# Kernel tuning notes

Hardware: AMD Instinct MI355X
Metric: run time of the kernel (lower is better)

Reference implementation:

```python
import jax, jax.numpy as jnp
from jax import lax

D_MODEL = 1024
BATCH = 2
SEQ = 16384
DEPTH = 4

N_MIXERS = 2
HEAD_DIM = 64
NSA_HEADS = D_MODEL // HEAD_DIM
NSA_KV_GROUPS = 4
NSA_HEADS_PER_GROUP = NSA_HEADS // NSA_KV_GROUPS
CMP_BLOCK = 32
CMP_STRIDE = 16
CMP_HIDDEN = 256
SLC_BLOCK = 64
SLC_TOPK = 16
WINDOW = 512
Q_BLOCK = 128
N_BRANCHES = 3
NSA_Q_WIDTH = NSA_HEADS * HEAD_DIM
NSA_KV_WIDTH = NSA_KV_GROUPS * HEAD_DIM
NSA_PROJ = NSA_Q_WIDTH + 2 * N_BRANCHES * NSA_KV_WIDTH + N_BRANCHES * NSA_HEADS
ROPE_THETA = 500000.0
ROPE_DIM = HEAD_DIM // 4
RWKV_HEAD_SIZE = 64
RWKV_HEADS = D_MODEL // RWKV_HEAD_SIZE
DECAY_LORA = 64
AAA_LORA = 64
MV_LORA = 32
GATE_LORA = 160
D_FF = 4 * D_MODEL
N_NSA = (DEPTH + N_MIXERS - 1) // N_MIXERS
N_RWKV = DEPTH // N_MIXERS
N_VRES = max(N_RWKV - 1, 0)
NORM_EPS = 1e-5
GN_EPS = 64e-5
NEG_INF = -1e30
SEL_FORCE = 1e30


def rms_norm(x, g):
    xf = x.astype(jnp.float32)
    y = xf * lax.rsqrt(jnp.mean(xf * xf, axis=-1, keepdims=True) + NORM_EPS)
    return (y * g).astype(x.dtype)


def partial_rope(x, pos):
    half = ROPE_DIM // 2
    inv = ROPE_THETA ** (-jnp.arange(0, ROPE_DIM, 2, dtype=jnp.float32) / ROPE_DIM)
    ang = pos.astype(jnp.float32)[:, None] * inv[None, :]
    cos = jnp.cos(ang)[:, None, :]
    sin = jnp.sin(ang)[:, None, :]
    x1 = x[..., :half].astype(jnp.float32)
    x2 = x[..., half:ROPE_DIM].astype(jnp.float32)
    rot = jnp.concatenate([x1 * cos - x2 * sin, x2 * cos + x1 * sin], axis=-1)
    return jnp.concatenate([rot.astype(x.dtype), x[..., ROPE_DIM:]], axis=-1)


def compress_blocks(t, pe, w1, w2):
    B, S, G, dh = t.shape
    ratio = CMP_BLOCK // CMP_STRIDE
    n_chunks = S // CMP_STRIDE
    n_cmp = n_chunks - ratio + 1
    c = t.reshape(B, n_chunks, CMP_STRIDE, G, dh)
    blocks = jnp.concatenate([c[:, i:i + n_cmp] for i in range(ratio)], axis=2)
    blocks = blocks + pe[None, None, :, None, :]
    flat = jnp.moveaxis(blocks, 3, 2).reshape(B, n_cmp, G, CMP_BLOCK * dh)
    return jax.nn.gelu(flat @ w1) @ w2


def nsa_mixer(h, w_in, pe_k, w1_k, w2_k, pe_v, w1_v, w2_v, w_out):
    B, S, _ = h.shape
    G, Hg, dh = NSA_KV_GROUPS, NSA_HEADS_PER_GROUP, HEAD_DIM
    proj = h @ w_in
    q = proj[..., :NSA_Q_WIDTH].reshape(B, S, NSA_HEADS, dh)
    kv = [proj[..., NSA_Q_WIDTH + i * NSA_KV_WIDTH:NSA_Q_WIDTH + (i + 1) * NSA_KV_WIDTH].reshape(B, S, G, dh)
          for i in range(2 * N_BRANCHES)]
    k_cmp, v_cmp, k_slc, v_slc, k_win, v_win = kv
    gates = jax.nn.sigmoid(proj[..., NSA_Q_WIDTH + 2 * N_BRANCHES * NSA_KV_WIDTH:].astype(jnp.float32))
    gates = gates.reshape(B, S, G, Hg, N_BRANCHES)
    pos = jnp.arange(S)
    q = partial_rope(q, pos)
    k_cmp = partial_rope(k_cmp, pos)
    k_slc = partial_rope(k_slc, pos)
    k_win = partial_rope(k_win, pos)

    kc = compress_blocks(k_cmp, pe_k, w1_k, w2_k)
    vc = compress_blocks(v_cmp, pe_v, w1_v, w2_v)
    n_cmp = kc.shape[1]
    cmp_end = jnp.arange(n_cmp) * CMP_STRIDE + CMP_BLOCK - 1

    n_slc = S // SLC_BLOCK
    n_sel = min(SLC_TOPK, n_slc)
    ks_blocks = k_slc.reshape(B, n_slc, SLC_BLOCK, G, dh).transpose(0, 3, 1, 2, 4)
    vs_blocks = v_slc.reshape(B, n_slc, SLC_BLOCK, G, dh).transpose(0, 3, 1, 2, 4)
    ci = jnp.arange(n_cmp)[:, None]
    sj = jnp.arange(n_slc)[None, :]
    overlap = ((ci * CMP_STRIDE <= sj * SLC_BLOCK + SLC_BLOCK - 1)
               & (ci * CMP_STRIDE + CMP_BLOCK - 1 >= sj * SLC_BLOCK)).astype(jnp.float32)

    kw_pad = jnp.pad(k_win, ((0, 0), (WINDOW, 0), (0, 0), (0, 0)))
    vw_pad = jnp.pad(v_win, ((0, 0), (WINDOW, 0), (0, 0), (0, 0)))
    scale = HEAD_DIM ** -0.5
    b_idx = jnp.arange(B)[:, None, None, None]
    g_idx = jnp.arange(G)[None, :, None, None]
    blk = jnp.arange(n_slc)

    def query_block(bi):
        t0 = bi * Q_BLOCK
        tpos = t0 + jnp.arange(Q_BLOCK)
        qb = lax.dynamic_slice_in_dim(q, t0, Q_BLOCK, axis=1).reshape(B, Q_BLOCK, G, Hg, dh)
        gb = lax.dynamic_slice_in_dim(gates, t0, Q_BLOCK, axis=1)

        s_c = jnp.einsum('btghd,bngd->bghtn', qb, kc).astype(jnp.float32) * scale
        valid_c = cmp_end[None, :] <= tpos[:, None]
        p_c = jax.nn.softmax(jnp.where(valid_c, s_c, NEG_INF), axis=-1) * valid_c
        o_c = jnp.einsum('bghtn,bngd->btghd', p_c.astype(vc.dtype), vc)

        imp = jnp.einsum('bgtn,ns->bgts', p_c.sum(axis=2), overlap)
        cur = (tpos // SLC_BLOCK)[:, None]
        forced = (blk[None] == 0) | (blk[None] == cur) | (blk[None] == cur - 1)
        imp = jnp.where(forced, SEL_FORCE, jnp.where(blk[None] <= cur, imp, NEG_INF))
        _, idx = lax.top_k(imp, n_sel)
        k_sel = ks_blocks[b_idx, g_idx, idx]
        v_sel = vs_blocks[b_idx, g_idx, idx]
        s_s = jnp.einsum('btghd,bgtnkd->bghtnk', qb, k_sel).astype(jnp.float32) * scale
        kpos = idx[..., None] * SLC_BLOCK + jnp.arange(SLC_BLOCK)
        valid_s = (kpos <= tpos[None, None, :, None, None])[:, :, None]
        s_s = jnp.where(valid_s, s_s, NEG_INF).reshape(B, G, Hg, Q_BLOCK, n_sel * SLC_BLOCK)
        p_s = jax.nn.softmax(s_s, axis=-1).reshape(B, G, Hg, Q_BLOCK, n_sel, SLC_BLOCK)
        o_s = jnp.einsum('bghtnk,bgtnkd->btghd', p_s.astype(v_sel.dtype), v_sel)

        kw = lax.dynamic_slice_in_dim(kw_pad, t0, Q_BLOCK + WINDOW, axis=1)
        vw = lax.dynamic_slice_in_dim(vw_pad, t0, Q_BLOCK + WINDOW, axis=1)
        wpos = t0 - WINDOW + jnp.arange(Q_BLOCK + WINDOW)
        valid_w = ((wpos[None] <= tpos[:, None]) & (wpos[None] > tpos[:, None] - WINDOW)
                   & (wpos[None] >= 0))
        s_w = jnp.einsum('btghd,bkgd->bghtk', qb, kw).astype(jnp.float32) * scale
        p_w = jax.nn.softmax(jnp.where(valid_w, s_w, NEG_INF), axis=-1)
        o_w = jnp.einsum('bghtk,bkgd->btghd', p_w.astype(vw.dtype), vw)

        o = gb[..., 0:1] * o_c + gb[..., 1:2] * o_s + gb[..., 2:3] * o_w
        return o.reshape(B, Q_BLOCK, NSA_Q_WIDTH).astype(h.dtype)

    out = lax.map(query_block, jnp.arange(S // Q_BLOCK))
    out = jnp.moveaxis(out, 0, 1).reshape(B, S, NSA_Q_WIDTH)
    return out @ w_out


def rwkv7_mixer(h, v_first, x_mix, w_rkv, w0, w1, w2, a0, a1, a2, g1, g2,
                k_k, k_a, r_k, ln_w, ln_b, w_out, v_res):
    B, S, D = h.shape
    H, N = RWKV_HEADS, RWKV_HEAD_SIZE
    f32 = jnp.float32
    dx = jnp.pad(h, ((0, 0), (1, 0), (0, 0)))[:, :-1] - h
    xr, xw, xk, xv, xa, xg = (h + dx * x_mix[i] for i in range(6))
    r = xr @ w_rkv[0]
    k = xk @ w_rkv[1]
    v = xv @ w_rkv[2]
    w_log = -jax.nn.softplus(-(w0 + jnp.tanh(xw @ w1) @ w2).astype(f32)) - 0.5
    decay = jnp.exp(-jnp.exp(w_log))
    if v_res is None:
        v_first = v
    else:
        v0, v1, v2 = v_res
        v = v + (v_first - v) * jax.nn.sigmoid(v0 + (xv @ v1) @ v2)
    a = jax.nn.sigmoid((a0 + (xa @ a1) @ a2).astype(f32))
    g = jax.nn.sigmoid(xg @ g1) @ g2

    def heads(t):
        return t.astype(f32).reshape(B, S, H, N)

    kk = heads(k * k_k)
    kk = kk / jnp.maximum(jnp.sqrt(jnp.sum(kk * kk, axis=-1, keepdims=True)), 1e-12)
    kh = heads(k.astype(f32) * (1.0 + (a - 1.0) * k_a.astype(f32)))
    rh, vh, wh, ah = heads(r), heads(v), heads(decay), heads(a)

    def step(state, inp):
        r_t, w_t, k_t, v_t, kk_t, a_t = inp
        sa = jnp.einsum('bhij,bhj->bhi', state, -kk_t)
        state = (state * w_t[:, :, None, :] + sa[..., None] * (kk_t * a_t)[:, :, None, :]
                 + v_t[..., None] * k_t[:, :, None, :])
        return state, jnp.einsum('bhij,bhj->bhi', state, r_t)

    xs = tuple(jnp.moveaxis(t, 1, 0) for t in (rh, wh, kh, vh, kk, ah))
    _, ys = lax.scan(step, jnp.zeros((B, H, N, N), f32), xs)
    y = jnp.moveaxis(ys, 0, 1)
    mu = jnp.mean(y, axis=-1, keepdims=True)
    var = jnp.mean(jnp.square(y - mu), axis=-1, keepdims=True)
    yn = ((y - mu) * lax.rsqrt(var + GN_EPS)).reshape(B, S, D) * ln_w + ln_b
    bonus = jnp.sum(rh * kh * r_k.astype(f32).reshape(H, N), axis=-1, keepdims=True) * vh
    y = yn + bonus.reshape(B, S, D)
    return (y.astype(h.dtype) * g) @ w_out, v_first


def sq_relu_mlp(h, w1, w2):
    return jnp.square(jax.nn.relu(h @ w1)) @ w2


def setup_inputs(seed: int = 0) -> dict:
    key = jax.random.key(seed)
    ks = iter(jax.random.split(key, 64))
    f32 = jnp.float32

    def nrm(shape, scale):
        return jax.random.normal(next(ks), shape, f32) * scale

    D = D_MODEL
    return {
        "x": nrm((BATCH, SEQ, D), 1.0),
        "norm_mix": 1.0 + nrm((DEPTH, D), 0.02),
        "norm_mlp": 1.0 + nrm((DEPTH, D), 0.02),
        "norm_final": 1.0 + nrm((D,), 0.02),
        "mlp_w1": nrm((DEPTH, D, D_FF), D ** -0.5),
        "mlp_w2": nrm((DEPTH, D_FF, D), D_FF ** -0.5),
        "nsa_w_in": nrm((N_NSA, D, NSA_PROJ), D ** -0.5),
        "nsa_cmp_pe_k": nrm((N_NSA, CMP_BLOCK, HEAD_DIM), 0.1),
        "nsa_cmp_w1_k": nrm((N_NSA, CMP_BLOCK * HEAD_DIM, CMP_HIDDEN), (CMP_BLOCK * HEAD_DIM) ** -0.5),
        "nsa_cmp_w2_k": nrm((N_NSA, CMP_HIDDEN, HEAD_DIM), CMP_HIDDEN ** -0.5),
        "nsa_cmp_pe_v": nrm((N_NSA, CMP_BLOCK, HEAD_DIM), 0.1),
        "nsa_cmp_w1_v": nrm((N_NSA, CMP_BLOCK * HEAD_DIM, CMP_HIDDEN), (CMP_BLOCK * HEAD_DIM) ** -0.5),
        "nsa_cmp_w2_v": nrm((N_NSA, CMP_HIDDEN, HEAD_DIM), CMP_HIDDEN ** -0.5),
        "nsa_w_out": nrm((N_NSA, NSA_Q_WIDTH, D), NSA_Q_WIDTH ** -0.5),
        "rwkv_x_mix": jax.random.uniform(next(ks), (N_RWKV, 6, D), f32),
        "rwkv_w_rkv": nrm((N_RWKV, 3, D, D), D ** -0.5),
        "rwkv_w0": jax.random.uniform(next(ks), (N_RWKV, D), f32, minval=-6.5, maxval=-1.5),
        "rwkv_w1": nrm((N_RWKV, D, DECAY_LORA), D ** -0.5),
        "rwkv_w2": nrm((N_RWKV, DECAY_LORA, D), 0.1 * DECAY_LORA ** -0.5),
        "rwkv_a0": nrm((N_RWKV, D), 0.1),
# ... rest of the reference not shown
```

## Files before the change

### kernel.hip

```cpp
#include <hip/hip_runtime.h>
#include <hip/hip_cooperative_groups.h>
#include <cstdio>
#include <cstdint>
namespace cg = cooperative_groups;

#define LAS __attribute__((address_space(3)))
typedef unsigned short bf16_t;
typedef short bf16x8 __attribute__((ext_vector_type(8)));
typedef float f32x4 __attribute__((ext_vector_type(4)));
typedef float f32x2 __attribute__((ext_vector_type(2)));
typedef unsigned u32x4 __attribute__((ext_vector_type(4)));
typedef unsigned u32x2 __attribute__((ext_vector_type(2)));
typedef _Float16 h16;
typedef _Float16 h16x2 __attribute__((ext_vector_type(2)));

constexpr int S = 16384, NB = 2, M = NB * S, D = 1024, FF = 4096;
constexpr int NWAVES = 8, NTHREADS = 512;
constexpr int LDS_BYTES = 147456;
constexpr size_t MiB = 1u << 20;
constexpr size_t WS_W = 0;
constexpr size_t W_MLP1 = 0, W_MLP2 = 8 * MiB;
constexpr size_t W_NSA_IN = 16 * MiB, W_NSA_V = 21 * MiB, W_NSA_O = 22 * MiB, W_C1K = 24 * MiB, W_C1V = 25 * MiB, W_C2K = 26 * MiB, W_C2V = 26 * MiB + 256 * 1024, W_CBIAS = 26 * MiB + 512 * 1024;
constexpr size_t W_RW_IN = 16 * MiB, W_RW_W2 = 31 * MiB, W_RW_A2 = 31 * MiB + 256 * 1024, W_RW_V2 = 31 * MiB + 512 * 1024, W_RW_G2 = 31 * MiB + 768 * 1024, W_RW_O = 33 * MiB;
constexpr size_t WS_ROPE = 36 * MiB;
constexpr size_t WS_VF = 40 * MiB;
constexpr size_t ACT = 104 * MiB;
constexpr size_t A_HN = ACT;
constexpr size_t A_Q = ACT + 65 * MiB;
constexpr size_t A_KF = ACT + 129 * MiB;
constexpr size_t A_VF = ACT + 194 * MiB;
constexpr size_t A_GATES = ACT + 226 * MiB;
constexpr size_t A_CHK = ACT + 233 * MiB, A_CHV = ACT + 237 * MiB, A_KC = ACT + 241 * MiB, A_VC = ACT + 242 * MiB;
constexpr size_t A_HID = ACT + 65 * MiB;
constexpr size_t A_R = ACT + 65 * MiB, A_K = ACT + 129 * MiB, A_V2 = ACT + 193 * MiB, A_A = ACT + 257 * MiB, A_LH = ACT + 321 * MiB;
constexpr size_t WS_NEED = ACT + 370 * MiB;

__device__ __forceinline__ int lane_id() { return (int)__builtin_amdgcn_mbcnt_hi(~0u, __builtin_amdgcn_mbcnt_lo(~0u, 0u)); }
__device__ __forceinline__ unsigned cvt_pk_bf16(float lo, float hi) { unsigned r; asm volatile("v_cvt_pk_bf16_f32 %0, %1, %2" : "=v"(r) : "v"(lo), "v"(hi)); return r; }
__device__ __forceinline__ unsigned pk_h16(float lo, float hi) { h16x2 v; v.x = (h16)lo; v.y = (h16)hi; return __builtin_bit_cast(unsigned, v); }
__device__ __forceinline__ float bf2f(bf16_t b) { return __uint_as_float(((unsigned)b) << 16); }
__device__ __forceinline__ float wave_sum(float v) {
#pragma unroll
    for (int o = 1; o < 64; o <<= 1) v += __shfl_xor(v, o);
    return v;
}
__device__ __forceinline__ float sigmoidf_(float x) { return 1.0f / (1.0f + __expf(-x)); }
__device__ __forceinline__ float tanhf_(float x) { float e = __expf(-2.0f * fabsf(x)); float t = (1.0f - e) / (1.0f + e); return x < 0.f ? -t : t; }

namespace pg8 {
constexpr int BM = 256, BK = 64, HALF = 128, HTB = HALF * BK * 2, STAGE_BYTES = 8 * HTB, NXCD = 8, WGM = 8;
__host__ __device__ __forceinline__ int lds_byte(int r, int c) { const int st = (r >> 4) * 2 + (c >> 5), rr = r & 15, cc = c & 31, ob = rr * 64 + cc * 2; return st * 1024 + (ob ^ (((ob >> 9) & 1) << 5)); }
__host__ __device__ __forceinline__ void stage_rc(int b, int& R, int& C) { const int st = b / 1024, sb = b % 1024, swz = sb ^ (((sb >> 9) & 1) << 5); R = (st >> 1) * 16 + swz / 64; C = (st & 1) * 32 + (swz % 64) / 2; }
__host__ __device__ __forceinline__ int perm32(int rho) { const int n = rho >> 4, i = rho & 15; return 8 * (i >> 2) + 4 * n + (i & 3); }
struct Unit { int pm, pn; };
struct Gemm { const bf16_t* A; const bf16_t* Bt; int M, N, K, lda, ldb, amode; };
struct StaticOrder {
    int nM, nN, nwg, G, c;
    __device__ void init(int M_, int N_, int G_, int c_) { nM = M_ / BM; nN = N_ / BM; nwg = nM * nN; G = G_; c = c_; }
    __device__ bool next(int i, Unit& u) const {
        const long L = (long)i * G + c; if (L >= nwg) return false;
        int wgid = (int)L; { const int q = nwg / NXCD, r = nwg % NXCD, xcd = wgid % NXCD, off = wgid / NXCD; wgid = (xcd < r ? xcd * (q + 1) : r * (q + 1) + (xcd - r) * q) + off; }
        const int nig = WGM * nN, gid = wgid / nig, fm = gid * WGM, gsz = (nM - fm) < WGM ? (nM - fm) : WGM;
        u.pm = fm + ((wgid % nig) % gsz); u.pn = (wgid % nig) / gsz; return true;
    }
};
__device__ __forceinline__ const char* a_base(const Gemm& g, int pm) { const size_t row = (size_t)pm * BM + (g.amode == 1 ? (size_t)(pm / 64) : 0); return (const char*)g.A + row * (size_t)g.lda * 2; }

template <class Epi, bool ALIGN_EPI>
__device__ __forceinline__ void gemm_phase(LAS unsigned char* lds, const Gemm g, const StaticOrder& S, const Epi& E, int tid_in) {
    int tid = tid_in; asm volatile("" : "+v"(tid));
    const int wid = __builtin_amdgcn_readfirstlane(tid >> 6), lane = tid & 63, wr = wid >> 2, wc = wid & 3, fr = lane & 15, fq = lane >> 4;
    int K = g.K; asm volatile("" : "+s"(K));
    const int nt = K / BK;
    unsigned voffA[2], voffB[2];
#pragma unroll
    for (int i = 0; i < 2; ++i) { int R, C; stage_rc(tid * 16 + i * 8192, R, C); const int Rb = Epi::PERM ? ((R & ~31) + perm32(R & 31)) : R;
        voffA[i] = (unsigned)(R * g.lda + C) * 2u; voffB[i] = (unsigned)(Rb * g.ldb + C) * 2u; }
    const size_t kstep = (size_t)(BK * 2);
    const size_t hstepA = (size_t)HALF * g.lda * 2, hstepB = (size_t)HALF * g.ldb * 2;
    const size_t tstepB = 2 * hstepB;
    const unsigned ldsw = (unsigned)wid * 1024u;
    const int aoff = lds_byte(wr * 64 + fr, fq * 8), boff = lds_byte(wc * 32 + fr, fq * 8);
#define PG8_SA(b, h) (((b) * 2 + (h)) * HTB)
#define PG8_SB(b, h) ((4 + (b) * 2 + (h)) * HTB)
#define PG8_STAGE(bufoff, gbase, voff) do { _Pragma("unroll") for (int _i = 0; _i < 2; ++_i) \
        __builtin_amdgcn_global_load_lds((const unsigned*)((const char*)(gbase) + (voff)[_i]), (LAS unsigned*)(lds + (bufoff) + ldsw + _i * 8192), 16, 0, 0); } while (0)
#define PG8_LDA(dst, b, h) do { _Pragma("unroll") for (int m = 0; m < 4; ++m) _Pragma("unroll") for (int k = 0; k < 2; ++k) dst[m][k] = *(const LAS bf16x8*)(lds + PG8_SA(b, h) + aoff + m * 2048 + k * 1024); } while (0)
#define PG8_LDB(dst, b, h) do { _Pragma("unroll") for (int n = 0; n < 2; ++n) _Pragma("unroll") for (int k = 0; k < 2; ++k) dst[n][k] = *(const LAS bf16x8*)(lds + PG8_SB(b, h) + boff + n * 2048 + k * 1024); } while (0)
#define PG8_MMA(ai, bj, At, Bt) do { __builtin_amdgcn_s_setprio(1); _Pragma("unroll") for (int m = 0; m < 4; ++m) _Pragma("unroll") for (int n = 0; n < 2; ++n) _Pragma("unroll") for (int k = 0; k < 2; ++k) \
        acc[ai][bj][m][n] = __builtin_amdgcn_mfma_f32_16x16x32_bf16(Bt[n][k], At[m][k], acc[ai][bj][m][n], 0, 0, 0); __builtin_amdgcn_s_setprio(0); } while (0)
#define PG8_WAIT_V(n) asm volatile("s_waitcnt vmcnt(" #n ")" ::: "memory")
#define PG8_WAIT_L(n) asm volatile("s_waitcnt lgkmcnt(" #n ")" ::: "memory")
#define PG8_BAR __builtin_amdgcn_s_barrier()
#define PG8_SCHED __builtin_amdgcn_sched_barrier(0)
    Unit cur, nxt; int ui = 0;
    if (!S.next(0, cur)) return;
    f32x4 acc[2][2][4][2];
#pragma unroll
    for (int a = 0; a < 2; ++a)
#pragma unroll
        for (int b = 0; b < 2; ++b)
#pragma unroll
            for (int m = 0; m < 4; ++m)
#pragma unroll
                for (int n = 0; n < 2; ++n) acc[a][b][m][n] = (f32x4){0.f, 0.f, 0.f, 0.f};
    bf16x8 At[4][2], B0[2][2], B1[2][2];
    const char* cA = a_base(g, cur.pm); const char* cB = (const char*)g.Bt + (size_t)cur.pn * tstepB;
    PG8_STAGE(PG8_SB(0, 0), cB, voffB); PG8_STAGE(PG8_SB(0, 1), cB + hstepB, voffB); PG8_STAGE(PG8_SA(0, 0), cA, voffA); PG8_STAGE(PG8_SA(0, 1), cA + hstepA, voffA);
    if (wr == 1) PG8_BAR;
    PG8_WAIT_V(2); PG8_BAR;
    PG8_STAGE(PG8_SB(1, 0), cB + kstep, voffB); PG8_STAGE(PG8_SA(1, 0), cA + kstep, voffA); PG8_STAGE(PG8_SB(1, 1), cB + hstepB + kstep, voffB);
    PG8_WAIT_V(6); PG8_BAR;
    for (;;) {
        const bool has_next = S.next(ui + 1, nxt);
        const char* nA = has_next ? a_base(g, nxt.pm) : cA; const char* nB = has_next ? (const char*)g.Bt + (size_t)nxt.pn * tstepB : cB;
        for (int t = 0; t < nt; t += 2) {
            const bool last = (t == nt - 2);
            const char* a1 = cA + (size_t)(t + 1) * kstep;
            const char* a2 = last ? nA : cA + (size_t)(t + 2) * kstep; const char* b2 = last ? nB : cB + (size_t)(t + 2) * kstep;
            const char* a3 = a2 + kstep; const char* b3 = b2 + kstep;
            PG8_LDB(B0, 0, 0); PG8_LDB(B1, 0, 1); PG8_SCHED; PG8_LDA(At, 0, 0); PG8_STAGE(PG8_SA(1, 1), a1 + hstepA, voffA);
            PG8_WAIT_V(8); PG8_WAIT_L(0); PG8_BAR; PG8_MMA(0, 0, At, B0); PG8_MMA(0, 1, At, B1); PG8_BAR; PG8_SCHED;
            PG8_LDA(At, 0, 1); PG8_STAGE(PG8_SB(0, 0), b2, voffB); PG8_STAGE(PG8_SB(0, 1), b2 + hstepB, voffB); PG8_STAGE(PG8_SA(0, 0), a2, voffA);
            PG8_WAIT_V(8); PG8_WAIT_L(0); PG8_BAR; PG8_MMA(1, 0, At, B0); PG8_MMA(1, 1, At, B1); PG8_BAR; PG8_SCHED;
            PG8_LDB(B0, 1, 0); PG8_LDB(B1, 1, 1); PG8_SCHED; PG8_LDA(At, 1, 0); PG8_STAGE(PG8_SA(0, 1), a2 + hstepA, voffA);
            PG8_WAIT_V(8); PG8_WAIT_L(0); PG8_BAR; PG8_MMA(0, 0, At, B0); PG8_MMA(0, 1, At, B1); PG8_BAR; PG8_SCHED;
            PG8_LDA(At, 1, 1); PG8_STAGE(PG8_SB(1, 0), b3, voffB); PG8_STAGE(PG8_SB(1, 1), b3 + hstepB, voffB); PG8_STAGE(PG8_SA(1, 0), a3, voffA);
            PG8_WAIT_V(8); PG8_WAIT_L(0); PG8_BAR; PG8_MMA(1, 0, At, B0); PG8_MMA(1, 1, At, B1); PG8_BAR; PG8_SCHED;
        }
        if constexpr (ALIGN_EPI) { if (wr == 0) PG8_BAR; }
        E(acc, cur, wr, wc, fr, fq);
        if (!has_next) break;
#pragma unroll
        for (int a = 0; a < 2; ++a)
#pragma unroll
            for (int b = 0; b < 2; ++b)
#pragma unroll
                for (int m = 0; m < 4; ++m)
#pragma unroll
                    for (int n = 0; n < 2; ++n) acc[a][b][m][n] = (f32x4){0.f, 0.f, 0.f, 0.f};
        cur = nxt; cA = nA; cB = nB; ++ui;
        if constexpr (ALIGN_EPI) { if (wr == 1) PG8_BAR; }
    }
    PG8_WAIT_V(0);
    if constexpr (!ALIGN_EPI) { if (wr == 0) PG8_BAR; }
    PG8_BAR;
#undef PG8_SA
#undef PG8_SB
#undef PG8_STAGE
#undef PG8_LDA
#undef PG8_LDB
#undef PG8_MMA
#undef PG8_WAIT_V
#undef PG8_WAIT_L
#undef PG8_BAR
#undef PG8_SCHED
}
template <class F> struct EpiP {
    static constexpr bool PERM = true; F f;
    __device__ __forceinline__ void operator()(const f32x4 (&acc)[2][2][4][2], const Unit& u, int wr, int wc, int fr, int fq) const {
#pragma unroll
        for (int ai = 0; ai < 2; ++ai)
#pragma unroll
            for (int m = 0; m < 4; ++m) { int row = u.pm * BM + ai * HALF + wr * 64 + m * 16 + fr; asm volatile("" : "+v"(row));
#pragma unroll
                for (int bj = 0; bj < 2; ++bj) { const int col0 = u.pn * BM + bj * HALF + wc * 32 + 8 * fq; f(row, col0, acc[ai][bj][m][0], acc[ai][bj][m][1]); } asm volatile("" ::: "memory"); }
    }
};
template <class F> struct EpiN {
    static constexpr bool PERM = false; F f;
    __device__ __forceinline__ void operator()(const f32x4 (&acc)[2][2][4][2], const Unit& u, int wr, int wc, int fr, int fq) const {
#pragma unroll
        for (int ai = 0; ai < 2; ++ai)
#pragma unroll
            for (int m = 0; m < 4; ++m) { int row = u.pm * BM + ai * HALF + wr * 64 + m * 16 + fr; asm volatile("" : "+v"(row));
#pragma unroll
                for (int bj = 0; bj < 2; ++bj)
// ... 413 lines not shown
}

__device__ __forceinline__ void nsa_attention(const bf16_t* Q, const bf16_t* KF, const bf16_t* VF, const bf16_t* KC, const bf16_t* VC, const float* gates, bf16_t* OUT, LAS unsigned char* lds, int G, int wave, int lane_) {
    int lane0 = lane_; asm volatile("" : "+v"(lane0));
    LAS float* imp = (LAS float*)(lds + wave * 18432);
    LAS float* tl = imp;
    LAS int* sel = (LAS int*)(lds + wave * 18432 + 16384);
    LAS unsigned* smask32 = (LAS unsigned*)(lds + wave * 18432 + 16384 + 1088);
    LAS unsigned char* blist = (LAS unsigned char*)(lds + wave * 18432 + 16384 + 1088 + 512);
    const bool xcd_map = (G % 8) == 0;
    const int nslots = xcd_map ? (G >> 3) * NWAVES : G * NWAVES, slot = xcd_map ? ((int)blockIdx.x >> 3) * NWAVES + wave : (int)blockIdx.x * NWAVES + wave;
    const int ntask = xcd_map ? 1024 : 8192;
#pragma unroll 1
    for (int task = slot; task < ntask; task += nslots) {
        int lane = lane0; asm volatile("" : "+v"(lane)); lane &= 63;
        const int col = lane & 15, rq = lane >> 4;
        const int tilei = xcd_map ? task : (task >> 3), bg = xcd_map ? ((int)blockIdx.x & 7) : (task & 7), b = bg >> 2, g = bg & 3, t0 = tilei * 16, t = t0 + col;
        const size_t rowq = (size_t)b * S + t;
        const bf16_t* qrow = Q + rowq * D + (g * 4) * 64 + 8 * rq;
        const float* grow = gates + rowq * 48 + g * 12;
        const int cur_max = (t0 + 15) >> 6;
        int n_end = 4 * (cur_max + 1); if (n_end > 1024) n_end = 1024;
        const int nchunk_c = (n_end + 31) >> 5;
        const bf16_t* kc_l = KC + (size_t)bg * 65536 + (size_t)col * 64 + 8 * rq;
        const bf16_t* vc_l = VC + (size_t)bg * 65536 + (size_t)col * 32 + 8 * rq;
        {
        AttnState gs[4]; bf16x8 gq[4][2];
#pragma unroll
        for (int h = 0; h < 4; ++h) { gq[h][0] = ld8(qrow + h * 64); gq[h][1] = ld8(qrow + h * 64 + 32); attn_init(gs[h]); }
        attn_chunksN<4>(gs, gq, nchunk_c,
            [&](int ci) { return kc_l + (size_t)ci * 2048; }, [&](int ci) { return vc_l + (size_t)ci * 2048; },
            [&](int, int) { return true; },
            [&](int, int ci) { return 16 * (ci * 32 + 31) + 31 <= t0; },
            [&](int, int ci) { const int nhi = (t >= 31) ? ((t - 31) >> 4) : -1; return krange(0, nhi - ci * 32 - 4 * rq); });
        {
            float mc[4], lc[4];
#pragma unroll
            for (int h = 0; h < 4; ++h) { const float lt = colsum(gs[h].l); mc[h] = gs[h].m; lc[h] = (gs[h].m > -1e29f && lt > 0.f) ? 1.0f / lt : 0.f; }
            {
                float carry = 0.f;
#pragma unroll 1
                for (int kc = 0; kc < nchunk_c; ++kc) {
#pragma unroll
                    for (int tt = 0; tt < 2; ++tt) {
                        const bf16x8 k0 = ld8(kc_l + (size_t)kc * 2048 + tt * 1024), k1 = ld8(kc_l + (size_t)kc * 2048 + tt * 1024 + 32);
                        float own = 0.f, p3 = 0.f;
#pragma unroll
                        for (int h = 0; h < 4; ++h) {
                            f32x4 sc = mfma16(k0, gq[h][0], (f32x4){0.f, 0.f, 0.f, 0.f}); sc = mfma16(k1, gq[h][1], sc);
#pragma unroll
                            for (int i = 0; i < 4; ++i) { const int n = kc * 32 + tt * 16 + 4 * rq + i; const float p = (16 * n + 31 <= t) ? __builtin_amdgcn_exp2f(sc[i] - mc[h]) * lc[h] : 0.f; own += p; if (i == 3) p3 += p; }
                        }
                        const float up = __shfl(p3, (lane + 48) & 63);
                        const float add = (rq == 0) ? carry : up;
                        imp[col * 256 + kc * 8 + tt * 4 + rq] = own + add;
                        carry = __shfl(p3, col + 48);
                    }
                }
            }
#pragma unroll 1
            for (int c = 0; c < 16; ++c) {
                const int tc = t0 + c, cur = tc >> 6;
                if (cur < 16) { if (lane <= cur) sel[c * 17 + lane] = lane; if (lane == 0) sel[c * 17 + 16] = cur + 1; }
                else {
                    unsigned key[4];
#pragma unroll
                    for (int jx = 0; jx < 4; ++jx) { const int sb = lane + 64 * jx; const float v = imp[c * 256 + sb]; key[jx] = (sb >= 1 && sb <= cur - 2) ? ((__float_as_uint(v) & 0xFFFFFF00u) | (unsigned)(255 - sb)) : 0u; }
                    if (lane == 0) { sel[c * 17 + 0] = 0; sel[c * 17 + 1] = cur - 1; sel[c * 17 + 2] = cur; sel[c * 17 + 16] = 16; }
#pragma unroll 1
                    for (int r = 0; r < 13; ++r) {
                        unsigned best = max(max(key[0], key[1]), max(key[2], key[3]));
                        best = wave_max_u32(best);
                        if (lane == 0) sel[c * 17 + 3 + r] = 255 - (int)(best & 255u);
#pragma unroll
                        for (int jx = 0; jx < 4; ++jx) if (key[jx] == best) key[jx] = 0u;
                    }
                }
            }
#pragma unroll
            for (int h = 0; h < 4; ++h) { const float gc = grow[h * 3 + 0] * lc[h];
#pragma unroll
                for (int d = 0; d < 4; ++d)
#pragma unroll
                    for (int i = 0; i < 4; ++i) tl[(h * 16 + d * 4 + i) * 64 + lane] = gs[h].o[d][i] * gc; }
        }
        }
        {
            smask32[lane] = 0u; smask32[64 + lane] = 0u;
#pragma unroll
            for (int k4 = 0; k4 < 4; ++k4) { const int pp = lane + 64 * k4, c = pp >> 4, e = pp & 15; if (e < sel[c * 17 + 16]) { const int jb = sel[c * 17 + e]; atomicOr((unsigned*)(smask32 + (jb >> 1)), 1u << (c + 16 * (jb & 1))); } }
            const bf16_t* ks_b = KF + (size_t)1 * KF_STRIDE + (size_t)bg * S * 64 + (size_t)col * 64 + 8 * rq;
            const bf16_t* vs_b = VF + (size_t)bg * S * 64 + (size_t)col * 32 + 8 * rq;
            const int tokl = col >> 2, hd = col & 3;
            {
                int nblk = 0;
#pragma unroll
                for (int k4 = 0; k4 < 4; ++k4) { const int jb = lane + 64 * k4; const unsigned mk = (smask32[jb >> 1] >> (16 * (jb & 1))) & 0xFFFFu;
                    const unsigned long long bal = __ballot(mk != 0u); const int pos = nblk + __popcll(bal & ((1ull << lane) - 1ull)); if (mk != 0u) blist[pos] = (unsigned char)jb; nblk += __popcll(bal); }
                AttnState hs[4]; bf16x8 hq[4][2];
#pragma unroll
                for (int cg = 0; cg < 4; ++cg) { const bf16_t* qp = Q + ((size_t)b * S + t0 + 4 * cg + tokl) * D + (g * 4 + hd) * 64 + 8 * rq; hq[cg][0] = ld8(qp); hq[cg][1] = ld8(qp + 32); attn_init(hs[cg]); }
                auto blk_of = [&](int ci) { return (int)__builtin_amdgcn_readfirstlane((int)blist[ci >> 1]); };
                auto msk_of = [&](int jb) { return (unsigned)__builtin_amdgcn_readfirstlane((int)((smask32[jb >> 1] >> (16 * (jb & 1))) & 0xFFFFu)); };
                const int tb = t0;
                attn_chunksN<4>(hs, hq, nblk * 2,
                    [&](int ci) { return ks_b + (size_t)(blk_of(ci) * 2 + (ci & 1)) * 2048; },
                    [&](int ci) { return vs_b + (size_t)(blk_of(ci) * 2 + (ci & 1)) * 2048; },
                    [&](int cg, int ci) { return ((msk_of(blk_of(ci)) >> (4 * cg)) & 15u) != 0u; },
                    [&](int cg, int ci) { const int jb = blk_of(ci); return ((msk_of(jb) >> (4 * cg)) & 15u) == 15u && jb * 64 + (ci & 1) * 32 + 31 <= tb + 4 * cg; },
                    [&](int cg, int ci) { const int jb = blk_of(ci); const unsigned mk = msk_of(jb); const int tok = 4 * cg + tokl; const int kp0 = jb * 64 + (ci & 1) * 32 + 4 * rq;
                        return krange(0, ((mk >> tok) & 1u) ? (tb + tok - kp0) : -1); });
#pragma unroll
                for (int cg = 0; cg < 4; ++cg) { const int tok = 4 * cg + tokl;
                    const float lt = colsum(hs[cg].l); const float inv = (hs[cg].m > -1e29f && lt > 0.f) ? 1.0f / lt : 0.f;
                    const float gsv = gates[((size_t)b * S + t0 + tok) * 48 + g * 12 + hd * 3 + 1] * inv;
#pragma unroll
                    for (int d = 0; d < 4; ++d)
#pragma unroll
                        for (int i = 0; i < 4; ++i) tl[(hd * 16 + d * 4 + i) * 64 + tok + 16 * rq] += hs[cg].o[d][i] * gsv; }
            }
        }
        {
            int lo = t0 - 511; if (lo < 0) lo = 0; const int c0 = lo >> 5, c1 = (t0 + 15) >> 5;
            const bf16_t* kw_b = KF + (size_t)2 * KF_STRIDE + (size_t)bg * S * 64 + (size_t)col * 64 + 8 * rq;
            const bf16_t* vw_b = VF + (size_t)1 * KF_STRIDE + (size_t)bg * S * 64 + (size_t)col * 32 + 8 * rq;
            {
                AttnState gs[4]; bf16x8 gq[4][2];
#pragma unroll
                for (int h = 0; h < 4; ++h) { gq[h][0] = ld8(qrow + h * 64); gq[h][1] = ld8(qrow + h * 64 + 32); attn_init(gs[h]); }
                attn_chunksN<4>(gs, gq, c1 - c0 + 1,
                    [&](int ci) { return kw_b + (size_t)(c0 + ci) * 2048; }, [&](int ci) { return vw_b + (size_t)(c0 + ci) * 2048; },
                    [&](int, int) { return true; },
                    [&](int, int ci) { return (c0 + ci) * 32 + 31 <= t0 && (c0 + ci) * 32 + 512 > t0 + 15; },
                    [&](int, int ci) { const int cb = (c0 + ci) * 32 + 4 * rq; return krange(t - 511 - cb, t - cb); });
#pragma unroll
                for (int h = 0; h < 4; ++h) { const float lt = colsum(gs[h].l); const float inv = (gs[h].m > -1e29f && lt > 0.f) ? 1.0f / lt : 0.f; const float gwv = grow[h * 3 + 2] * inv;
#pragma unroll
                    for (int d = 0; d < 4; ++d)
#pragma unroll
                        for (int i = 0; i < 4; ++i) tl[(h * 16 + d * 4 + i) * 64 + lane] += gs[h].o[d][i] * gwv; }
            }
        }
#pragma unroll
        for (int h = 0; h < 4; ++h)
#pragma unroll
            for (int d = 0; d < 4; ++d) { float v4[4];
#pragma unroll
                for (int i = 0; i < 4; ++i) v4[i] = tl[(h * 16 + d * 4 + i) * 64 + lane];
                u32x2 w; w.x = cvt_pk_bf16(v4[0], v4[1]); w.y = cvt_pk_bf16(v4[2], v4[3]);
                *(u32x2*)(OUT + rowq * D + (g * 4 + h) * 64 + d * 16 + 4 * rq) = w; }
    }
}

#define GSYNC() do { asm volatile("s_waitcnt vmcnt(0)" ::: "memory"); grid.sync(); } while (0)
__global__ void __launch_bounds__(NTHREADS, 2) fwd_kernel(Params P) {
    extern __shared__ __attribute__((aligned(16))) unsigned char lds_raw[];
    LAS unsigned char* lds = (LAS unsigned char*)lds_raw;
    cg::grid_group grid = cg::this_grid();
    int tidv = threadIdx.x;
    const int wave = __builtin_amdgcn_readfirstlane(tidv >> 6);
    const int G = gridDim.x, gw_k = blockIdx.x * NWAVES + wave, NGW = G * NWAVES;
    unsigned char* ws = P.ws;
    float* xres = P.out;
    LAS float* scr = (LAS float*)(lds + wave * 16384);
    const float* x_in = P.in[0];
    const float* norm_mix = P.in[1]; const float* norm_mlp = P.in[2]; const float* norm_final = P.in[3];
    const float* mlp_w1 = P.in[4]; const float* mlp_w2 = P.in[5];

    for (int layer = 0; layer < 4; ++layer) {
        int lane = tidv; asm volatile("" : "+v"(lane)); lane &= 63;
        int gw = gw_k; asm volatile("" : "+s"(gw));
        const bool is_rwkv = (layer & 1) != 0; const int lj = layer >> 1;
        const float* xsrc = (layer == 0) ? x_in : xres;
        {
            TJob j1{mlp_w1 + (size_t)layer * D * FF, FF, 0, FF, D, (bf16_t*)(ws + WS_W + W_MLP1), D, 0, 0, FF, D, nullptr, 0};
            transpose_job(j1, scr, gw, NGW, lane);
            TJob j2{mlp_w2 + (size_t)layer * FF * D, D, 0, D, FF, (bf16_t*)(ws + WS_W + W_MLP2), FF, 0, 0, D, FF, nullptr, 0};
            transpose_job(j2, scr, gw, NGW, lane);
            if (is_rwkv) {
                const float* mix = P.in[14] + (size_t)lj * 6 * D;
                bf16_t* WrT = (bf16_t*)(ws + WS_W + W_RW_IN);
                const float* wrkv = P.in[15] + (size_t)lj * 3 * D * D;
                for (int part = 0; part < 8; ++part) {
                    const float* W; int ldw, Nsrc, mi, r0, Npad;
                    if (part == 0) { W = wrkv; ldw = D; Nsrc = D; mi = 0; r0 = 0; Npad = D; }
                    else if (part == 1) { W = wrkv + (size_t)D * D; ldw = D; Nsrc = D; mi = 2; r0 = 1024; Npad = D; }
                    else if (part == 2) { W = wrkv + (size_t)2 * D * D; ldw = D; Nsrc = D; mi = 3; r0 = 2048; Npad = D; }
                    else if (part == 3) { W = P.in[17] + (size_t)lj * D * 64; ldw = 64; Nsrc = 64; mi = 1; r0 = 3072; Npad = 128; }
                    else if (part == 4) { W = P.in[20] + (size_t)lj * D * 64; ldw = 64; Nsrc = 64; mi = 4; r0 = 3200; Npad = 128; }
                    else if (part == 5) { W = P.in[22] + (size_t)lj * D * 160; ldw = 160; Nsrc = 160; mi = 5; r0 = 3328; Npad = 256; }
                    else if (part == 6) { W = P.in[31]; ldw = 32; Nsrc = (lj >= 1) ? 32 : 0; mi = 3; r0 = 3584; Npad = 128; }
                    else { W = P.in[31]; ldw = 32; Nsrc = 0; mi = 3; r0 = 3712; Npad = 128; }
                    TJob ja{W, ldw, 0, Nsrc, D, WrT, 2048, r0, 0, Npad, D, mix + mi * D, 1};
                    transpose_job(ja, scr, gw, NGW, lane);
                    TJob jb{W, ldw, 0, Nsrc, D, WrT, 2048, r0, 1024, Npad, D, mix + mi * D, 2};
                    transpose_job(jb, scr, gw, NGW, lane);
                }
                TJob jw{P.in[18] + (size_t)lj * 64 * D, D, 0, D, 64, (bf16_t*)(ws + WS_W + W_RW_W2), 128, 0, 0, D, 128, nullptr, 0}; transpose_job(jw, scr, gw, NGW, lane);
                TJob jaa{P.in[21] + (size_t)lj * 64 * D, D, 0, D, 64, (bf16_t*)(ws + WS_W + W_RW_A2), 128, 0, 0, D, 128, nullptr, 0}; transpose_job(jaa, scr, gw, NGW, lane);
                TJob jv{P.in[32], D, 0, D, (lj >= 1) ? 32 : 0, (bf16_t*)(ws + WS_W + W_RW_V2), 128, 0, 0, D, 128, nullptr, 0}; transpose_job(jv, scr, gw, NGW, lane);
                TJob jg{P.in[23] + (size_t)lj * 160 * D, D, 0, D, 160, (bf16_t*)(ws + WS_W + W_RW_G2), 256, 0, 0, D, 256, nullptr, 0}; transpose_job(jg, scr, gw, NGW, lane);
                TJob jo{P.in[29] + (size_t)lj * D * D, D, 0, D, D, (bf16_t*)(ws + WS_W + W_RW_O), D, 0, 0, D, D, nullptr, 0}; transpose_job(jo, scr, gw, NGW, lane);
                bf16_t* HN = (bf16_t*)(ws + A_HN);
                if (gw < 2) { u32x4* z = (u32x4*)(HN + (size_t)gw * (S + 1) * D); unsigned zz; asm volatile("v_mov_b32 %0, 0" : "=v"(zz)); for (int q = lane; q < D / 8; q += 64) z[q] = (u32x4){zz, zz, zz, zz}; }
                for (int m = gw; m < M; m += NGW) { const int b = m / S; rms_row_bf16(xsrc + (size_t)m * D, norm_mix + layer * D, HN + ((size_t)m + b + 1) * D, nullptr, lane); }
            } else {
                const float* win = P.in[6] + (size_t)lj * D * 2608;
                bf16_t* WnT = (bf16_t*)(ws + WS_W + W_NSA_IN); bf16_t* WvT = (bf16_t*)(ws + WS_W + W_NSA_V);
                for (int part = 0; part < 8; ++part) {
                    int n0src, Nsrc, r0, Npad; bf16_t* WT = WnT;
                    if (part == 0) { n0src = 0; Nsrc = 1024; r0 = 0; Npad = 1024; }
                    else if (part == 1) { n0src = 1024; Nsrc = 256; r0 = 1024; Npad = 256; }
                    else if (part == 2) { n0src = 1024 + 512; Nsrc = 256; r0 = 1280; Npad = 256; }
                    else if (part == 3) { n0src = 1024 + 1024; Nsrc = 256; r0 = 1536; Npad = 256; }
                    else if (part == 4) { n0src = 1024 + 256; Nsrc = 256; r0 = 1792; Npad = 256; }
                    else if (part == 5) { n0src = 2560; Nsrc = 48; r0 = 2048; Npad = 256; }
                    else if (part == 6) { n0src = 1024 + 768; Nsrc = 256; r0 = 0; Npad = 256; WT = WvT; }
                    else { n0src = 1024 + 1280; Nsrc = 256; r0 = 256; Npad = 256; WT = WvT; }
                    TJob jn{win, 2608, n0src, Nsrc, D, WT, D, r0, 0, Npad, D, nullptr, 0}; transpose_job(jn, scr, gw, NGW, lane);
                }
                TJob jo{P.in[13] + (size_t)lj * D * D, D, 0, D, D, (bf16_t*)(ws + WS_W + W_NSA_O), D, 0, 0, D, D, nullptr, 0}; transpose_job(jo, scr, gw, NGW, lane);
                TJob jc1k{P.in[8] + (size_t)lj * 2048 * 256, 256, 0, 256, 2048, (bf16_t*)(ws + WS_W + W_C1K), 2048, 0, 0, 256, 2048, nullptr, 0}; transpose_job(jc1k, scr, gw, NGW, lane);
                TJob jc1v{P.in[11] + (size_t)lj * 2048 * 256, 256, 0, 256, 2048, (bf16_t*)(ws + WS_W + W_C1V), 2048, 0, 0, 256, 2048, nullptr, 0}; transpose_job(jc1v, scr, gw, NGW, lane);
                TJob jc2k{P.in[9] + (size_t)lj * 256 * 64, 64, 0, 64, 256, (bf16_t*)(ws + WS_W + W_C2K), 256, 0, 0, 256, 256, nullptr, 0}; transpose_job(jc2k, scr, gw, NGW, lane);
                TJob jc2v{P.in[12] + (size_t)lj * 256 * 64, 64, 0, 64, 256, (bf16_t*)(ws + WS_W + W_C2V), 256, 0, 0, 256, 256, nullptr, 0}; transpose_job(jc2v, scr, gw, NGW, lane);
                {
                    int ln = lane; asm volatile("" : "+v"(ln));
                    float* cb = (float*)(ws + WS_W + W_CBIAS);
#pragma unroll 1
                    for (int o = gw; o < 512; o += NGW) { const int isv = o >> 8, c = o & 255;
                        const float* pe = (isv ? P.in[10] : P.in[7]) + (size_t)lj * 2048; const float* w1 = (isv ? P.in[11] : P.in[8]) + (size_t)lj * 2048 * 256;
                        float acc = 0.f;
#pragma unroll 1
                        for (int k = ln; k < 2048; k += 64) acc += pe[k] * w1[(size_t)k * 256 + c];
                        acc = wave_sum(acc); if (ln == 0) cb[o] = acc; }
                    if (layer == 0) {
                        float* rt = (float*)(ws + WS_ROPE);
                        int tix = tidv; asm volatile("" : "+v"(tix)); const int gt = (int)blockIdx.x * NTHREADS + tix;
#pragma unroll 1
                        for (int e = gt; e < S * 8; e += G * NTHREADS) { const int tt = e >> 3, i = e & 7;
                            const float invf = (i == 0) ? 1.0f : (i == 1) ? 0.1939227432012558f : (i == 2) ? 0.03760603070259094f : (i == 3) ? 0.007292664609849453f : (i == 4) ? 0.0014142135623842478f : (i == 5) ? 0.00027424818836152554f : (i == 6) ? 5.318296098266728e-05f : 1.0313386155758053e-05f;
                            const float ang = (float)tt * invf; const double rev = (double)ang * 0.15915494309189535; const float fr = (float)(rev - __builtin_rint(rev));
                            rt[tt * 16 + i] = __builtin_amdgcn_cosf(fr); rt[tt * 16 + 8 + i] = __builtin_amdgcn_sinf(fr); }
                    }
                }
                for (int m = gw; m < M; m += NGW) rms_row_bf16(xsrc + (size_t)m * D, norm_mix + layer * D, (bf16_t*)(ws + A_HN) + (size_t)m * D, (layer == 0) ? xres + (size_t)m * D : nullptr, lane);
            }
        }
        GSYNC();
        if (!is_rwkv) {
            bf16_t* HN = (bf16_t*)(ws + A_HN); bf16_t* Qb = (bf16_t*)(ws + A_Q); bf16_t* KFb = (bf16_t*)(ws + A_KF); bf16_t* VFb = (bf16_t*)(ws + A_VF);
            float* GT = (float*)(ws + A_GATES); bf16_t* CHK = (bf16_t*)(ws + A_CHK); bf16_t* CHV = (bf16_t*)(ws + A_CHV); bf16_t* KCb = (bf16_t*)(ws + A_KC); bf16_t* VCb = (bf16_t*)(ws + A_VC);
            {
                pg8::Gemm g{HN, (const bf16_t*)(ws + WS_W + W_NSA_IN), M, 2304, D, D, D, 0};
                pg8::StaticOrder so; so.init(M, 2304, G, (int)blockIdx.x);
                pg8::EpiP<FNsaIn> E{FNsaIn{Qb, KFb, GT, (const float*)(ws + WS_ROPE)}};
                pg8::gemm_phase<pg8::EpiP<FNsaIn>, true>(lds, g, so, E, tidv);
                pg8::Gemm g2{(const bf16_t*)(ws + WS_W + W_NSA_V), HN, 512, M, D, D, D, 0};
                pg8::StaticOrder so2; so2.init(512, M, G, (int)blockIdx.x);
                pg8::EpiP<FNsaVT> E2{FNsaVT{VFb}};
                pg8::gemm_phase<pg8::EpiP<FNsaVT>, true>(lds, g2, so2, E2, tidv);
            }
            GSYNC();
            {
                pg8::StaticOrder so; so.init(8192, 256, G, (int)blockIdx.x);
                { pg8::Gemm g{KFb, (const bf16_t*)(ws + WS_W + W_C1K), 8192, 256, 2048, 1024, 2048, 0}; pg8::EpiP<FCmp1> E{FCmp1{CHK, (const float*)(ws + WS_W + W_CBIAS)}}; pg8::gemm_phase<pg8::EpiP<FCmp1>, true>(lds, g, so, E, tidv); }
                { pg8::Gemm g{KFb + 3 * KF_STRIDE, (const bf16_t*)(ws + WS_W + W_C1V), 8192, 256, 2048, 1024, 2048, 0}; pg8::EpiP<FCmp1> E{FCmp1{CHV, (const float*)(ws + WS_W + W_CBIAS) + 256}}; pg8::gemm_phase<pg8::EpiP<FCmp1>, true>(lds, g, so, E, tidv); }
            }
            GSYNC();
            {
                { pg8::StaticOrder so; so.init(8192, 256, G, (int)blockIdx.x); pg8::Gemm g{CHK, (const bf16_t*)(ws + WS_W + W_C2K), 8192, 256, 256, 256, 256, 0}; pg8::EpiP<FCmp2K> E{FCmp2K{KCb}}; pg8::gemm_phase<pg8::EpiP<FCmp2K>, true>(lds, g, so, E, tidv); }
                { pg8::StaticOrder so; so.init(256, 8192, G, (int)blockIdx.x); pg8::Gemm g{(const bf16_t*)(ws + WS_W + W_C2V), CHV, 256, 8192, 256, 256, 256, 0}; pg8::EpiP<FCmp2VT> E{FCmp2VT{VCb}}; pg8::gemm_phase<pg8::EpiP<FCmp2VT>, true>(lds, g, so, E, tidv); }
            }
            GSYNC();
            nsa_attention(Qb, KFb, VFb, KCb, VCb, GT, HN, lds, G, wave, lane_id());
            tidv = wave * 64 + (lane_id() & 63); asm volatile("" : "+v"(tidv)); tidv &= 511; lane = tidv & 63;
            GSYNC();
            {
                pg8::StaticOrder so; so.init(M, D, G, (int)blockIdx.x);
                pg8::Gemm g{HN, (const bf16_t*)(ws + WS_W + W_NSA_O), M, D, D, D, D, 0}; pg8::EpiN<FResAdd> E{FResAdd{xres}}; pg8::gemm_phase<pg8::EpiN<FResAdd>, true>(lds, g, so, E, tidv);
            }
            GSYNC();
        }
        if (is_rwkv) {
            h16* Rb = (h16*)(ws + A_R); h16* Kb = (h16*)(ws + A_K); h16* Ab = (h16*)(ws + A_A); h16* EWb = (h16*)(ws + A_HN);
            h16* Vb = (lj == 0) ? (h16*)(ws + WS_VF) : (h16*)(ws + A_V2);
            h16* Yraw = (lj == 0) ? (h16*)(ws + A_V2) : (h16*)(ws + WS_VF);
            bf16_t* LH = (bf16_t*)(ws + A_LH);
            {
                pg8::Gemm g{(const bf16_t*)(ws + A_HN), (const bf16_t*)(ws + WS_W + W_RW_IN), M, 3840, 2048, D, 2048, 1};
                pg8::StaticOrder so; so.init(M, 3840, G, (int)blockIdx.x);
                pg8::EpiP<FRwIn> E{FRwIn{Rb, Kb, Vb, LH}};
                pg8::gemm_phase<pg8::EpiP<FRwIn>, true>(lds, g, so, E, tidv);
            }
            GSYNC();
            {
                pg8::StaticOrder so; so.init(M, D, G, (int)blockIdx.x);
                { pg8::Gemm g{LH, (const bf16_t*)(ws + WS_W + W_RW_W2), M, D, 128, 768, 128, 0}; pg8::EpiP<FLoraW> E{FLoraW{EWb, P.in[16] + lj * D}}; pg8::gemm_phase<pg8::EpiP<FLoraW>, true>(lds, g, so, E, tidv); }
                { pg8::Gemm g{LH + 128, (const bf16_t*)(ws + WS_W + W_RW_A2), M, D, 128, 768, 128, 0}; pg8::EpiP<FLoraA> E{FLoraA{Ab, P.in[19] + lj * D}}; pg8::gemm_phase<pg8::EpiP<FLoraA>, true>(lds, g, so, E, tidv); }
                if (lj >= 1) { pg8::Gemm g{LH + 512, (const bf16_t*)(ws + WS_W + W_RW_V2), M, D, 128, 768, 128, 0}; pg8::EpiP<FLoraV> E{FLoraV{Vb, (const h16*)(ws + WS_VF), P.in[30]}}; pg8::gemm_phase<pg8::EpiP<FLoraV>, true>(lds, g, so, E, tidv); }
            }
            GSYNC();
            rwkv_scan2(Rb, Kb, Vb, EWb, Ab, P.in[24] + lj * D, P.in[25] + lj * D, Yraw, lds, wave, lane);
            GSYNC();
            rwkv_gn(Rb, Kb, Vb, Ab, Yraw, P.in[25] + lj * D, P.in[26] + lj * D, P.in[27] + lj * D, P.in[28] + lj * D, gw, NGW, lane);
            GSYNC();
            {
                pg8::StaticOrder so; so.init(M, D, G, (int)blockIdx.x);
                pg8::Gemm g{LH + 256, (const bf16_t*)(ws + WS_W + W_RW_G2), M, D, 256, 768, 256, 0}; pg8::EpiP<FGate> E{FGate{(bf16_t*)Kb, Rb}}; pg8::gemm_phase<pg8::EpiP<FGate>, true>(lds, g, so, E, tidv);
            }
            GSYNC();
            {
                pg8::StaticOrder so; so.init(M, D, G, (int)blockIdx.x);
                pg8::Gemm g{(const bf16_t*)Kb, (const bf16_t*)(ws + WS_W + W_RW_O), M, D, D, D, D, 0}; pg8::EpiN<FResAdd> E{FResAdd{xres}}; pg8::gemm_phase<pg8::EpiN<FResAdd>, true>(lds, g, so, E, tidv);
            }
            GSYNC();
        }
        for (int m = gw; m < M; m += NGW) rms_row_bf16(xres + (size_t)m * D, norm_mlp + layer * D, (bf16_t*)(ws + A_HN) + (size_t)m * D, nullptr, lane);
        GSYNC();
        {
            pg8::Gemm g{(const bf16_t*)(ws + A_HN), (const bf16_t*)(ws + WS_W + W_MLP1), M, FF, D, D, D, 0};
            pg8::StaticOrder so; so.init(M, FF, G, (int)blockIdx.x);
            pg8::EpiP<FRelu2> E{FRelu2{(bf16_t*)(ws + A_HID)}};
            pg8::gemm_phase<pg8::EpiP<FRelu2>, true>(lds, g, so, E, tidv);
        }
        GSYNC();
        {
            pg8::Gemm g{(const bf16_t*)(ws + A_HID), (const bf16_t*)(ws + WS_W + W_MLP2), M, D, FF, FF, FF, 0};
            pg8::StaticOrder so; so.init(M, D, G, (int)blockIdx.x);
            pg8::EpiN<FResAdd> E{FResAdd{xres}};
            pg8::gemm_phase<pg8::EpiN<FResAdd>, true>(lds, g, so, E, tidv);
        }
        GSYNC();
    }
    for (int m = gw_k; m < M; m += NGW) {
        int lane2 = tidv; asm volatile("" : "+v"(lane2)); lane2 &= 63;
        f32x4* xr = (f32x4*)(xres + (size_t)m * D) + lane2; const f32x4* gr = (const f32x4*)norm_final + lane2;
        f32x4 v[4]; float s = 0.f;
#pragma unroll
        for (int j = 0; j < 4; ++j) { v[j] = xr[64 * j]; s += (v[j].x * v[j].x + v[j].y * v[j].y) + (v[j].z * v[j].z + v[j].w * v[j].w); }
        const float r = rsqrtf(wave_sum(s) * (1.f / D) + 1e-5f);
#pragma unroll
        for (int j = 0; j < 4; ++j) { const f32x4 gg = gr[64 * j]; xr[64 * j] = v[j] * r * gg; }
    }
}

extern "C" void kernel_launch(void* const* d_in, const int* in_sizes, int n_in, void* d_out, int out_size, void* d_ws, size_t ws_size, hipStream_t stream) {
    static int grid = 0;
    if (grid == 0) {
        if (n_in != 33 || out_size != M * D || ws_size < WS_NEED) { fprintf(stderr, "kernel_launch: unexpected sizes n_in %d out %d ws %zu (need %zu)\n", n_in, out_size, ws_size, (size_t)WS_NEED); grid = -1; return; }
        int dev = 0, cus = 0, per_cu = 0;
        hipGetDevice(&dev);
        hipDeviceGetAttribute(&cus, hipDeviceAttributeMultiprocessorCount, dev);
        if (hipFuncSetAttribute((const void*)fwd_kernel, hipFuncAttributeMaxDynamicSharedMemorySize, LDS_BYTES) != hipSuccess) { fprintf(stderr, "hipFuncSetAttribute failed\n"); grid = -1; return; }
        hipOccupancyMaxActiveBlocksPerMultiprocessor(&per_cu, (const void*)fwd_kernel, NTHREADS, LDS_BYTES);
        if (per_cu < 1) { fprintf(stderr, "occupancy query returned %d\n", per_cu); per_cu = 1; }
        (void)hipGetLastError();
        grid = cus * 1;
    }
    if (grid < 0) return;
    Params p{};
    for (int i = 0; i < 33; ++i) p.in[i] = (const float*)d_in[i];
    p.out = (float*)d_out; p.ws = (unsigned char*)d_ws;
    void* args[] = {&p};
    hipError_t e = hipLaunchCooperativeKernel((const void*)fwd_kernel, dim3(grid), dim3(NTHREADS), args, LDS_BYTES, stream);
    if (e != hipSuccess) fprintf(stderr, "cooperative launch failed: %s (grid %d)\n", hipGetErrorString(e), grid);
}
```

Before: 13.54 ms.

## Replace cooperative grid sync with hierarchical per-XCD atomic barrier

Swaps cg grid.sync for a two-level barrier. Blocks first count in per-XCD counters, then one leader per XCD arrives at a top-level counter and releases its XCD via a generation word. This is meant to cut cross-die atomic traffic and lower barrier latency across the many phase syncs. It also rotates the static tile order for the V-side compression GEMMs so blocks spread across different tiles than the K-side. It adds a memset of the barrier words before each launch, and relies on a spin timeout for safety, which risks correctness if the per-XCD counts are wrong.

After: 12.79 ms. 1.06x faster.

```diff
diff --git a/kernel.hip b/kernel.hip
--- a/kernel.hip
+++ b/kernel.hip
@@ -16,13 +16,14 @@
 
 constexpr int S = 16384, NB = 2, M = NB * S, D = 1024, FF = 4096;
 constexpr int NWAVES = 8, NTHREADS = 512;
-constexpr int LDS_BYTES = 147456;
+constexpr int LDS_BYTES = 147456 + 64;
 constexpr size_t MiB = 1u << 20;
 constexpr size_t WS_W = 0;
 constexpr size_t W_MLP1 = 0, W_MLP2 = 8 * MiB;
 constexpr size_t W_NSA_IN = 16 * MiB, W_NSA_V = 21 * MiB, W_NSA_O = 22 * MiB, W_C1K = 24 * MiB, W_C1V = 25 * MiB, W_C2K = 26 * MiB, W_C2V = 26 * MiB + 256 * 1024, W_CBIAS = 26 * MiB + 512 * 1024;
 constexpr size_t W_RW_IN = 16 * MiB, W_RW_W2 = 31 * MiB, W_RW_A2 = 31 * MiB + 256 * 1024, W_RW_V2 = 31 * MiB + 512 * 1024, W_RW_G2 = 31 * MiB + 768 * 1024, W_RW_O = 33 * MiB;
 constexpr size_t WS_ROPE = 36 * MiB;
+constexpr size_t WS_BAR = 38 * MiB;
 constexpr size_t WS_VF = 40 * MiB;
 constexpr size_t ACT = 104 * MiB;
 constexpr size_t A_HN = ACT;
@@ -742,7 +743,63 @@
     }
 }
 
-#define GSYNC() do { asm volatile("s_waitcnt vmcnt(0)" ::: "memory"); grid.sync(); } while (0)
+#define XB_TMO      128
+#define XB_XCNT(j)  (256  + 64 * (j))
+#define XB_XSUB(j)  (1280 + 64 * (j))
+#define XB_XGEN(j)  (2304 + 64 * (j))
+#define XB_TOP      3328
+#define XB_TOPGEN   3392
+#define XCD_BAR_WORDS 3456
+#define XB_SPIN_CAP (1u << 22)
+__device__ __forceinline__ unsigned xb_ld(unsigned* p)              { return __hip_atomic_load(p, __ATOMIC_RELAXED, __HIP_MEMORY_SCOPE_AGENT); }
+__device__ __forceinline__ unsigned xb_add(unsigned* p, unsigned v) { return __hip_atomic_fetch_add(p, v, __ATOMIC_RELAXED, __HIP_MEMORY_SCOPE_AGENT); }
+__device__ __forceinline__ unsigned xb_xcc_id() { return (unsigned)__builtin_amdgcn_s_getreg((3 << 11) | 20) & 0xFu; }
+#define XB_SPIN(cond, bar) do { unsigned _sp = 0; while (cond) { __builtin_amdgcn_s_sleep(1); \
+    if ((++_sp & 255u) == 0u) { if (xb_ld(&(bar)[XB_TMO])) break; if (_sp > XB_SPIN_CAP) { atomicAdd(&(bar)[XB_TMO], 1u); break; } } } } while (0)
+struct XcdBarrier { unsigned* bar; unsigned x; volatile LAS unsigned* st; };
+__device__ __forceinline__ void xcd_barrier_complete(unsigned* bar, unsigned x, unsigned& nloc, unsigned& nx) {
+    const unsigned Gn = gridDim.x * gridDim.y * gridDim.z;
+    unsigned sum, cnt, mine, sp = 0u;
+    for (;;) {
+        sum = 0u; cnt = 0u; mine = 0u;
+#pragma unroll
+        for (unsigned j = 0; j < 16; ++j) { const unsigned c = xb_ld(&bar[XB_XCNT(j)]); sum += c; cnt += (c > 0u) ? 1u : 0u; mine = (j == x) ? c : mine; }
+        if (sum == Gn) break;
+        __builtin_amdgcn_s_sleep(1);
+        if ((++sp & 255u) == 0u) { if (xb_ld(&bar[XB_TMO])) break; if (sp > XB_SPIN_CAP) { atomicAdd(&bar[XB_TMO], 1u); break; } }
+    }
+    nloc = mine > 0u ? mine : 1u; nx = cnt > 0u ? cnt : 1u;
+}
+__device__ __forceinline__ void xcd_barrier(const XcdBarrier& b, bool leader) {
+    asm volatile("s_waitcnt vmcnt(0)" ::: "memory");
+    __syncthreads();
+    if (leader) {
+        unsigned* bar = b.bar;
+        __builtin_amdgcn_s_waitcnt(0);
+        unsigned nloc = b.st[0], nx = b.st[1];
+        if (nloc == 0u) { xcd_barrier_complete(bar, b.x, nloc, nx); b.st[0] = nloc; b.st[1] = nx; }
+        const unsigned old = xb_add(&bar[XB_XSUB(b.x)], 1u);
+        const unsigned gen = old / nloc;
+        if (old + 1u == (gen + 1u) * nloc) {
+            __builtin_amdgcn_fence(__ATOMIC_RELEASE, "agent");
+            asm volatile("s_waitcnt vmcnt(0)" ::: "memory");
+            const unsigned og = xb_add(&bar[XB_TOP], 1u);
+            const unsigned tg = og / nx;
+            if (og + 1u == (tg + 1u) * nx) xb_add(&bar[XB_TOPGEN], 1u);
+            else XB_SPIN(xb_ld(&bar[XB_TOPGEN]) == tg, bar);
+            __builtin_amdgcn_fence(__ATOMIC_ACQUIRE, "agent");
+            xb_add(&bar[XB_XGEN(b.x)], 1u);
+            asm volatile("s_waitcnt vmcnt(0)" ::: "memory");
+        } else {
+            XB_SPIN(xb_ld(&bar[XB_XGEN(b.x)]) == gen, bar);
+            __builtin_amdgcn_fence(__ATOMIC_ACQUIRE, "agent");
+            asm volatile("s_waitcnt vmcnt(0)" ::: "memory");
+        }
+    }
+    __syncthreads();
+}
+#define GSYNC() xcd_barrier(xbar, wave == 0 && lane_id() == 0)
+
 __global__ void __launch_bounds__(NTHREADS, 2) fwd_kernel(Params P) {
     extern __shared__ __attribute__((aligned(16))) unsigned char lds_raw[];
     LAS unsigned char* lds = (LAS unsigned char*)lds_raw;
@@ -757,6 +814,11 @@
     const float* norm_mix = P.in[1]; const float* norm_mlp = P.in[2]; const float* norm_final = P.in[3];
     const float* mlp_w1 = P.in[4]; const float* mlp_w2 = P.in[5];
 
+    XcdBarrier xbar; xbar.bar = (unsigned*)(ws + WS_BAR); xbar.x = xb_xcc_id(); xbar.st = (volatile LAS unsigned*)(lds + 147456);
+    if (tidv < 2) xbar.st[tidv] = 0u;
+    if (tidv == 0) (void)xb_add(&xbar.bar[XB_XCNT(xbar.x)], 1u);
+    __syncthreads();
+    grid.sync();
     for (int layer = 0; layer < 4; ++layer) {
         int lane = tidv; asm volatile("" : "+v"(lane)); lane &= 63;
         int gw = gw_k; asm volatile("" : "+s"(gw));
@@ -854,13 +916,14 @@
             GSYNC();
             {
                 pg8::StaticOrder so; so.init(8192, 256, G, (int)blockIdx.x);
+                pg8::StaticOrder sov; sov.init(8192, 256, G, (int)((blockIdx.x + G - G / 2) % G));
                 { pg8::Gemm g{KFb, (const bf16_t*)(ws + WS_W + W_C1K), 8192, 256, 2048, 1024, 2048, 0}; pg8::EpiP<FCmp1> E{FCmp1{CHK, (const float*)(ws + WS_W + W_CBIAS)}}; pg8::gemm_phase<pg8::EpiP<FCmp1>, true>(lds, g, so, E, tidv); }
-                { pg8::Gemm g{KFb + 3 * KF_STRIDE, (const bf16_t*)(ws + WS_W + W_C1V), 8192, 256, 2048, 1024, 2048, 0}; pg8::EpiP<FCmp1> E{FCmp1{CHV, (const float*)(ws + WS_W + W_CBIAS) + 256}}; pg8::gemm_phase<pg8::EpiP<FCmp1>, true>(lds, g, so, E, tidv); }
+                { pg8::Gemm g{KFb + 3 * KF_STRIDE, (const bf16_t*)(ws + WS_W + W_C1V), 8192, 256, 2048, 1024, 2048, 0}; pg8::EpiP<FCmp1> E{FCmp1{CHV, (const float*)(ws + WS_W + W_CBIAS) + 256}}; pg8::gemm_phase<pg8::EpiP<FCmp1>, true>(lds, g, sov, E, tidv); }
             }
             GSYNC();
             {
                 { pg8::StaticOrder so; so.init(8192, 256, G, (int)blockIdx.x); pg8::Gemm g{CHK, (const bf16_t*)(ws + WS_W + W_C2K), 8192, 256, 256, 256, 256, 0}; pg8::EpiP<FCmp2K> E{FCmp2K{KCb}}; pg8::gemm_phase<pg8::EpiP<FCmp2K>, true>(lds, g, so, E, tidv); }
-                { pg8::StaticOrder so; so.init(256, 8192, G, (int)blockIdx.x); pg8::Gemm g{(const bf16_t*)(ws + WS_W + W_C2V), CHV, 256, 8192, 256, 256, 256, 0}; pg8::EpiP<FCmp2VT> E{FCmp2VT{VCb}}; pg8::gemm_phase<pg8::EpiP<FCmp2VT>, true>(lds, g, so, E, tidv); }
+                { pg8::StaticOrder so; so.init(256, 8192, G, (int)((blockIdx.x + G - G / 2) % G)); pg8::Gemm g{(const bf16_t*)(ws + WS_W + W_C2V), CHV, 256, 8192, 256, 256, 256, 0}; pg8::EpiP<FCmp2VT> E{FCmp2VT{VCb}}; pg8::gemm_phase<pg8::EpiP<FCmp2VT>, true>(lds, g, so, E, tidv); }
             }
             GSYNC();
             nsa_attention(Qb, KFb, VFb, KCb, VCb, GT, HN, lds, G, wave, lane_id());
@@ -949,6 +1012,7 @@
         grid = cus * 1;
     }
     if (grid < 0) return;
+    if (hipMemsetAsync((char*)d_ws + WS_BAR, 0, 16384, stream) != hipSuccess) { fprintf(stderr, "hipMemsetAsync of the barrier words failed\n"); return; }
     Params p{};
     for (int i = 0; i < 33; ++i) p.in[i] = (const float*)d_in[i];
     p.out = (float*)d_out; p.ws = (unsigned char*)d_ws;
```
